# Optimization experiments

Measured on AMD Instinct MI355X. Metric: run time of the kernel, lower is better.

The kernel has to match this reference:

```python
"""Hybrid streaming-encoder block (Hymba-style parallel head groups).

One layer: x -> x + W_out( concat[ SGU(h) * silu(g_A), DiffAttn(h) * silu(g_B) ] ),
h = RMSNorm(x); then a final RMSNorm.
  head group A: gMLP spatial gating unit over 128-position blocks, 8 channel groups,
                block-causal at CHUNK=64 granularity inside each block.
  head group B: differential attention (two softmax maps, learned lambda, per-head
                RMSNorm, (1-lambda_init) scale), chunk-causal mask, T5 relative bias.
Inputs: x (BATCH, SEQ, D_MODEL) float32 plus parameters; output (BATCH, SEQ, D_MODEL).
"""
import math
import jax, jax.numpy as jnp
from jax import lax

D_MODEL = 2048
BATCH = 2
SEQ = 16384
DEPTH = 1

CHUNK = 64
D_MIX = D_MODEL
D_SGU = D_MIX // 2
D_ATT = D_MIX - D_SGU
SGU_GROUPS = 8
SGU_GROUP_DIM = D_SGU // SGU_GROUPS
SGU_BLOCK = 128
ATT_HEADS = 8
ATT_VDIM = D_ATT // ATT_HEADS
ATT_QKDIM = ATT_VDIM // 2
N_BUCKETS = 32
MAX_DISTANCE = 128
Q_BLOCK = 128
EPS = 1e-6
SPLITS = (D_SGU, 2 * D_SGU, 3 * D_SGU, 3 * D_SGU + D_ATT, 3 * D_SGU + 2 * D_ATT, 3 * D_SGU + 3 * D_ATT)
D_IN = 3 * D_SGU + 4 * D_ATT


def rms_norm(x, g):
    xf = x.astype(jnp.float32)
    y = xf * lax.rsqrt(jnp.mean(xf * xf, axis=-1, keepdims=True) + EPS)
    return (y * g.astype(jnp.float32)).astype(x.dtype)


def layer_norm(x, g, b):
    xf = x.astype(jnp.float32)
    mu = jnp.mean(xf, axis=-1, keepdims=True)
    xc = xf - mu
    y = xc * lax.rsqrt(jnp.mean(xc * xc, axis=-1, keepdims=True) + EPS)
    return (y * g.astype(jnp.float32) + b.astype(jnp.float32)).astype(x.dtype)


def t5_bucket(rel):
    nb = N_BUCKETS // 2
    max_exact = nb // 2
    side = jnp.where(rel > 0, nb, 0)
    n = jnp.abs(rel)
    nf = jnp.maximum(n, 1).astype(jnp.float32)
    large = max_exact + (jnp.log(nf / max_exact) / math.log(MAX_DISTANCE / max_exact)
                         * (nb - max_exact)).astype(jnp.int32)
    large = jnp.minimum(large, nb - 1)
    return side + jnp.where(n < max_exact, n, large)


def spatial_gating(u, v, ln_g, ln_b, w_s, b_s):
    B, S, _ = v.shape
    v = layer_norm(v, ln_g, ln_b)
    nblk = S // SGU_BLOCK
    vb = v.reshape(B, nblk, SGU_BLOCK, SGU_GROUPS, SGU_GROUP_DIM)
    t = jnp.arange(SGU_BLOCK)
    mask = (t[None, :] // CHUNK) <= (t[:, None] // CHUNK)
    w = jnp.where(mask[None], w_s, jnp.zeros((), w_s.dtype))
    mixed = jnp.einsum('gts,bnsgc->bntgc', w, vb) + b_s.T[None, None, :, :, None]
    return u * mixed.reshape(B, S, D_SGU)


def diff_attention(q, k, v, lam, rel_bias):
    B, S = q.shape[0], q.shape[1]
    nblk = S // Q_BLOCK
    scale = ATT_QKDIM ** -0.5
    kpos = jnp.arange(S, dtype=jnp.int32)
    kchunk = kpos // CHUNK
    qs = jnp.moveaxis(q.reshape(B, nblk, Q_BLOCK, ATT_HEADS, 2, ATT_QKDIM), 1, 0)
    neg = jnp.finfo(jnp.float32).min

    def one_block(args):
        i, qb = args
        qpos = i * Q_BLOCK + jnp.arange(Q_BLOCK, dtype=jnp.int32)
        rel = kpos[None, :] - qpos[:, None]
        bias = jnp.moveaxis(rel_bias[t5_bucket(rel)], -1, 0).astype(jnp.float32)
        allowed = kchunk[None, :] <= (qpos // CHUNK)[:, None]
        logits = jnp.einsum('bqhmd,bkhmd->bhmqk', qb, k).astype(jnp.float32) * scale
        logits = jnp.where(allowed, logits + bias[None, :, None], neg)
        p = jax.nn.softmax(logits, axis=-1)
        w = p[:, :, 0] - lam * p[:, :, 1]
        return jnp.einsum('bhqk,bkhd->bqhd', w.astype(v.dtype), v)

    out = lax.map(one_block, (jnp.arange(nblk, dtype=jnp.int32), qs))
    return jnp.moveaxis(out, 0, 1).reshape(B, S, ATT_HEADS, ATT_VDIM)


def setup_inputs(seed: int = 0) -> dict:
    key = jax.random.key(seed)
    ks = jax.random.split(key, 16)
    f = jnp.float32
    x = jax.random.normal(ks[0], (BATCH, SEQ, D_MODEL), f)
    norm_g = 1.0 + 0.02 * jax.random.normal(ks[1], (DEPTH, D_MODEL), f)
    w_in = jax.random.normal(ks[2], (DEPTH, D_MODEL, D_IN), f) * D_MODEL ** -0.5
    sgu_ln_g = 1.0 + 0.02 * jax.random.normal(ks[3], (DEPTH, D_SGU), f)
    sgu_ln_b = 0.02 * jax.random.normal(ks[4], (DEPTH, D_SGU), f)
    sgu_w = jax.random.normal(ks[5], (DEPTH, SGU_GROUPS, SGU_BLOCK, SGU_BLOCK), f) * SGU_BLOCK ** -0.5
    sgu_b = 1.0 + 0.1 * jax.random.normal(ks[6], (DEPTH, SGU_GROUPS, SGU_BLOCK), f)
    lambda_q1 = 0.1 * jax.random.normal(ks[7], (DEPTH, ATT_QKDIM), f)
    lambda_k1 = 0.1 * jax.random.normal(ks[8], (DEPTH, ATT_QKDIM), f)
    lambda_q2 = 0.1 * jax.random.normal(ks[9], (DEPTH, ATT_QKDIM), f)
    lambda_k2 = 0.1 * jax.random.normal(ks[10], (DEPTH, ATT_QKDIM), f)
    subln_g = 1.0 + 0.02 * jax.random.normal(ks[11], (DEPTH, ATT_VDIM), f)
    rel_bias = 0.5 * jax.random.normal(ks[12], (N_BUCKETS, ATT_HEADS), f)
    w_out = jax.random.normal(ks[13], (DEPTH, D_MIX, D_MODEL), f) * D_MIX ** -0.5
    final_g = 1.0 + 0.02 * jax.random.normal(ks[14], (D_MODEL,), f)
    return {"x": x, "norm_g": norm_g, "w_in": w_in, "sgu_ln_g": sgu_ln_g, "sgu_ln_b": sgu_ln_b,
            "sgu_w": sgu_w, "sgu_b": sgu_b, "lambda_q1": lambda_q1, "lambda_k1": lambda_k1,
            "lambda_q2": lambda_q2, "lambda_k2": lambda_k2, "subln_g": subln_g,
            "rel_bias": rel_bias, "w_out": w_out, "final_g": final_g}


def reference(x, norm_g, w_in, sgu_ln_g, sgu_ln_b, sgu_w, sgu_b, lambda_q1, lambda_k1,
              lambda_q2, lambda_k2, subln_g, rel_bias, w_out, final_g):
    B, S, _ = x.shape
    for l in range(DEPTH):
        lambda_init = 0.8 - 0.6 * math.exp(-0.3 * l)
        h = rms_norm(x, norm_g[l])
        z = jnp.einsum('bsd,de->bse', h, w_in[l])
        u, v, g_a, q, k, v_att, g_b = jnp.split(z, SPLITS, axis=-1)
        a_out = spatial_gating(jax.nn.gelu(u), jax.nn.gelu(v), sgu_ln_g[l], sgu_ln_b[l],
                               sgu_w[l], sgu_b[l])
        a_out = a_out * jax.nn.silu(g_a)
        lam = (jnp.exp(jnp.sum(lambda_q1[l].astype(jnp.float32) * lambda_k1[l].astype(jnp.float32)))
               - jnp.exp(jnp.sum(lambda_q2[l].astype(jnp.float32) * lambda_k2[l].astype(jnp.float32)))
               + lambda_init)
        q = q.reshape(B, S, ATT_HEADS, 2, ATT_QKDIM)
        k = k.reshape(B, S, ATT_HEADS, 2, ATT_QKDIM)
        v_att = v_att.reshape(B, S, ATT_HEADS, ATT_VDIM)
        o = diff_attention(q, k, v_att, lam, rel_bias)
        o = rms_norm(o, subln_g[l]) * (1.0 - lambda_init)
        b_out = o.reshape(B, S, D_ATT) * jax.nn.silu(g_b)
        y = jnp.concatenate([a_out, b_out], axis=-1)
        x = x + jnp.einsum('bse,ed->bsd', y, w_out[l])
    return rms_norm(x, final_g)
```

## Files before the change

kernel.hip:

```cpp
#include <hip/hip_runtime.h>
#include <hip/hip_cooperative_groups.h>
#include <cstdio>
#include <cstdint>
namespace cg = cooperative_groups;

#define DI __device__ __forceinline__
typedef unsigned short bf16_t;
using bf16x8 = __attribute__((ext_vector_type(8))) short;
using s16x4  = __attribute__((ext_vector_type(4))) short;
using f32x4  = __attribute__((ext_vector_type(4))) float;
using f32x16 = __attribute__((ext_vector_type(16))) float;
using u32x4  = __attribute__((ext_vector_type(4))) unsigned;
using u32x2  = __attribute__((ext_vector_type(2))) unsigned;
typedef short v4i16_t __attribute__((ext_vector_type(4)));
typedef __attribute__((address_space(3))) const char* lds_cptr;

constexpr int MTOK = 32768, SEQ = 16384, DM = 2048, DIN = 7168;
constexpr float EPS = 1e-6f;
constexpr float LOG2E = 1.4426950408889634f;
constexpr int NTHREADS = 512;
constexpr int LDS_BYTES = 131072;
#ifndef PHASE_MASK
#define PHASE_MASK 31
#endif
#ifndef PROBE_REP
#define PROBE_REP 0
#endif
#ifndef ATT_STAGGER
#define ATT_STAGGER 0
#endif

constexpr size_t SZ_H = (size_t)MTOK * DM * 2;
constexpr size_t SZ_WIN = (size_t)DIN * DM * 2;
constexpr size_t SZ_WOUT = (size_t)DM * DM * 2;
constexpr size_t SZ_SEG = (size_t)MTOK * 1024 * 2;
constexpr size_t WS_H = 0;
constexpr size_t WS_WIN = WS_H + SZ_H;
constexpr size_t WS_WOUT = WS_WIN + SZ_WIN;
constexpr size_t WS_U = WS_WOUT + SZ_WOUT;
constexpr size_t WS_GV = WS_U + SZ_SEG;
constexpr size_t WS_SGA = WS_GV + SZ_SEG;
constexpr size_t WS_SGB = WS_SGA + SZ_SEG;
constexpr size_t WS_Q = WS_SGB + SZ_SEG;
constexpr size_t WS_K = WS_Q + SZ_SEG;
constexpr size_t WS_V = WS_K + SZ_SEG;
constexpr size_t WS_Y = WS_V + SZ_SEG;
constexpr size_t WS_END = WS_Y + SZ_H;

struct Params {
    const float* in[15];
    float* out;
    char* ws;
};

typedef __bf16 bf16x2_t __attribute__((ext_vector_type(2)));
typedef float f32x2_t __attribute__((ext_vector_type(2)));
DI unsigned pk2(float lo, float hi) { f32x2_t v = {lo, hi}; bf16x2_t b = __builtin_convertvector(v, bf16x2_t); return __builtin_bit_cast(unsigned, b); }
DI float bflo(unsigned u) { return __uint_as_float(u << 16); }
DI float bfhi(unsigned u) { return __uint_as_float(u & 0xffff0000u); }
DI float wave_sum(float v) {
#pragma unroll
    for (int o = 1; o < 64; o <<= 1) v += __shfl_xor(v, o);
    return v;
}
DI float ex2(float x) { return __builtin_amdgcn_exp2f(x); }
DI int fresh_tid(int wid) { int z = 0; asm volatile("" : "+v"(z)); return wid * 64 + (int)__builtin_amdgcn_mbcnt_hi(~0u, __builtin_amdgcn_mbcnt_lo(~0u, (unsigned)z)); }
DI float gelu_f(float x) {
    const float c1 = 2.0f * 0.7978845608028654f * LOG2E, c2 = c1 * 0.044715f;
    const float z = x * (c1 + c2 * x * x);
    return x * __builtin_amdgcn_rcpf(1.0f + ex2(-z));
}
DI float silu_f(float x) { return x * __builtin_amdgcn_rcpf(1.0f + ex2(-x * LOG2E)); }
DI float swap_max(float m) { auto rr = __builtin_amdgcn_permlane32_swap(__float_as_uint(m), __float_as_uint(m), false, false); return __builtin_fmaxf(__uint_as_float(rr[0]), __uint_as_float(rr[1])); }
DI float swap_sum(float m) { auto rr = __builtin_amdgcn_permlane32_swap(__float_as_uint(m), __float_as_uint(m), false, false); return __uint_as_float(rr[0]) + __uint_as_float(rr[1]); }
DI s16x4 vtr(lds_cptr p) { return __builtin_bit_cast(s16x4, __builtin_amdgcn_ds_read_tr16_b64_v4i16((__attribute__((address_space(3))) v4i16_t*)p)); }
#define MFMA32(a, b, c) __builtin_amdgcn_mfma_f32_32x32x16_bf16((a), (b), (c), 0, 0, 0)
#define MFMA16(a, b, c) __builtin_amdgcn_mfma_f32_16x16x32_bf16((a), (b), (c), 0, 0, 0)

DI void p0_rmsnorm_rows(const float* x, const float* g, bf16_t* h, int gw, int nw, int lane) {
    for (int row = gw; row < MTOK; row += nw) {
        const f32x4* xr = (const f32x4*)(x + (size_t)row * DM) + lane;
        f32x4 v[8]; float s = 0.f;
#pragma unroll
        for (int j = 0; j < 8; ++j) { v[j] = xr[64 * j]; s += (v[j].x * v[j].x + v[j].y * v[j].y) + (v[j].z * v[j].z + v[j].w * v[j].w); }
        s = wave_sum(s);
        const float rstd = __builtin_amdgcn_rsqf(s * (1.0f / DM) + EPS);
        u32x2* o8 = (u32x2*)(h + (size_t)row * DM) + lane;
#pragma unroll
        for (int j = 0; j < 8; ++j) {
            const f32x4 gg = ((const f32x4*)g)[lane + 64 * j];
            u32x2 o; o.x = pk2(v[j].x * rstd * gg.x, v[j].y * rstd * gg.y); o.y = pk2(v[j].z * rstd * gg.z, v[j].w * rstd * gg.w);
            o8[64 * j] = o;
        }
    }
}
DI void p0_transpose_item(const float* W, int K, int N, bf16_t* WT, float* scr, int item, int lane) {
    const int nblk = N / 32, kb = item / nblk, nb = item % nblk, k0 = 64 * kb, n0 = 32 * nb;
#pragma unroll 8
    for (int i = 0; i < 32; ++i) { const int kk = 2 * i + (lane >> 5); scr[kk * 33 + (lane & 31)] = W[(size_t)(k0 + kk) * N + n0 + (lane & 31)]; }
    asm volatile("s_waitcnt vmcnt(0) lgkmcnt(0)" ::: "memory");
    const int c = lane & 7;
#pragma unroll
    for (int j = 0; j < 4; ++j) {
        const int n = (lane >> 3) + 8 * j; const float* s = scr + (8 * c) * 33 + n;
        u32x4 o; o.x = pk2(s[0], s[33]); o.y = pk2(s[66], s[99]); o.z = pk2(s[132], s[165]); o.w = pk2(s[198], s[231]);
        *(u32x4*)(WT + (size_t)(n0 + n) * K + k0 + 8 * c) = o;
    }
    asm volatile("s_waitcnt lgkmcnt(0)" ::: "memory");
}

constexpr int BM = 256, BK = 64, HALF = 128, HT = HALF * BK;
DI int lds_byte(int r, int c) { int st = (r >> 4) * 2 + (c >> 5), rr = r & 15, cc = c & 31, ob = rr * 64 + cc * 2; return st * 1024 + (ob ^ (((ob >> 9) & 1) << 5)); }
DI void stage_rc(int b, int& R, int& C) { int st = b / 1024, sb = b % 1024, swz = sb ^ (((sb >> 9) & 1) << 5); R = (st >> 1) * 16 + swz / 64; C = (st & 1) * 32 + (swz % 64) / 2; }

DI void tile_order(int L, int nM, int nN, int& pm, int& pn) {
    const int nwg = nM * nN; int wgid = L;
    { const int q = nwg / 8, r = nwg % 8, xcd = wgid % 8, off = wgid / 8; wgid = (xcd < r ? xcd * (q + 1) : r * (q + 1) + (xcd - r) * q) + off; }
    const int nig = 8 * nN, gid = wgid / nig, fm = gid * 8, gsz = (nM - fm) < 8 ? (nM - fm) : 8;
    pm = fm + ((wgid % nig) % gsz); pn = (wgid % nig) / gsz;
}

typedef __attribute__((address_space(3))) unsigned char* lds_ptr;
template <int EPI>
DI void gemm_epilogue(const f32x4 (&acc)[2][2][4][2], const int brow, const int bcol, const int wr, const int wc, const int fr, const int fq, const Params& p) {
    if (EPI == 0) {
        const int seg = bcol >> 10;
        bf16_t* segbase = (bf16_t*)(p.ws + (seg == 0 ? WS_U : seg == 1 ? WS_GV : seg == 2 ? WS_SGA : seg == 3 ? WS_Q : seg == 4 ? WS_K : seg == 5 ? WS_V : WS_SGB));
        const int c8 = (fq & 1) ? 16 + 4 * (fq - 1) : 4 * fq;
#pragma unroll
        for (int ai = 0; ai < 2; ++ai)
#pragma unroll
        for (int m = 0; m < 4; ++m) {
            const int row = brow + ai * HALF + wr * 64 + m * 16 + fr;
            const int bb = row >> 14, s = row & (SEQ - 1);
#pragma unroll
            for (int bj = 0; bj < 2; ++bj) {
                u32x2 og[2];
#pragma unroll
                for (int n = 0; n < 2; ++n) {
                    f32x4 v = acc[ai][bj][m][n];
                    if (seg == 1) { v.x = gelu_f(v.x); v.y = gelu_f(v.y); v.z = gelu_f(v.z); v.w = gelu_f(v.w); }
                    else if (seg == 3) { const float sc = 0.125f * LOG2E; v.x *= sc; v.y *= sc; v.z *= sc; v.w *= sc; }
                    og[n].x = pk2(v.x, v.y); og[n].y = pk2(v.z, v.w);
                }
                const auto rx = __builtin_amdgcn_permlane16_swap(og[0].x, og[1].x, false, false);
                const auto ry = __builtin_amdgcn_permlane16_swap(og[0].y, og[1].y, false, false);
                u32x4 o; o.x = rx[0]; o.y = ry[0]; o.z = rx[1]; o.w = ry[1];
                const int col = (bcol & 1023) + bj * HALF + wc * 32 + c8;
                size_t idx;
                if (seg <= 2 || seg == 6) idx = (size_t)row * 1024 + col;
                else if (seg == 3) { const int hh = col >> 7, mp = (col >> 6) & 1, d = col & 63;
                    idx = ((((size_t)((bb * 8 + hh) * 2 + mp) * (SEQ / 32) + (s >> 5)) * 4 + (d >> 4)) * 64 + (s & 31) + 32 * ((d >> 3) & 1)) * 8; }
                else if (seg == 4) { const int hh = col >> 7, mp = (col >> 6) & 1, d = col & 63;
                    idx = ((((size_t)(bb * 8 + hh) * 256 + (s >> 6)) * 2 + mp) * 8 + (d >> 3)) * 512 + (size_t)(s & 63) * 8; }
                else { const int hh = col >> 7, dv = col & 127;
                    idx = (((size_t)(bb * 8 + hh) * 256 + (s >> 6)) * 4 + (dv >> 5)) * 2048 + (size_t)(s & 63) * 32 + (dv & 31); }
                *(u32x4*)(segbase + idx) = o;
            }
            __builtin_amdgcn_sched_barrier(0);
        }
    } else {
        bf16_t* dl = (bf16_t*)(p.ws + WS_H);
        const int c8 = (fq & 1) ? 16 + 4 * (fq - 1) : 4 * fq;
#pragma unroll
        for (int ai = 0; ai < 2; ++ai)
#pragma unroll
        for (int m = 0; m < 4; ++m) {
            const int row = brow + ai * HALF + wr * 64 + m * 16 + fr;
#pragma unroll
            for (int bj = 0; bj < 2; ++bj) {
                u32x2 og[2];
#pragma unroll
                for (int n = 0; n < 2; ++n) { const f32x4 v = acc[ai][bj][m][n]; og[n].x = pk2(v.x, v.y); og[n].y = pk2(v.z, v.w); }
                const auto rx = __builtin_amdgcn_permlane16_swap(og[0].x, og[1].x, false, false);
                const auto ry = __builtin_amdgcn_permlane16_swap(og[0].y, og[1].y, false, false);
                u32x4 o; o.x = rx[0]; o.y = ry[0]; o.z = rx[1]; o.w = ry[1];
                const int col = bcol + bj * HALF + wc * 32 + c8;
                *(u32x4*)(dl + (size_t)row * DM + col) = o;
            }
        }
    }
}

template <int EPI>
DI void gemm_phase(lds_ptr lds, const bf16_t* __restrict__ Ag, const bf16_t* __restrict__ Btg, const int K, const int nM, const int nN, const int bid, const int G, const Params& p, const int wid0) {
    int tid_l = fresh_tid(wid0);
    const int tid = tid_l, wid = __builtin_amdgcn_readfirstlane(tid >> 6), lane = tid & 63, wr = wid >> 2, wc = wid & 3, fr = lane & 15, fq = lane >> 4;
    const int nt = K / BK, nunits = nM * nN;
    constexpr int HTB = HALF * BK * 2;
    unsigned voff[2];
#pragma unroll
    for (int i = 0; i < 2; ++i) { int R, C; stage_rc(tid * 16 + i * 8192, R, C); voff[i] = (unsigned)(R * K + C) * 2u; }
    const size_t kstep = (size_t)(BK * 2), hstep = (size_t)HALF * K * 2, tstep = 2 * hstep;
    const unsigned ldsw = (unsigned)wid * 1024u;
    const int aoff = lds_byte(wr * 64 + fr, fq * 8), boff = lds_byte(wc * 32 + fr, fq * 8);
#define SAo(b, h) (((b) * 2 + (h)) * HTB)
#define SBo(b, h) ((4 + (b) * 2 + (h)) * HTB)
#define STAGE(bufoff, gbase) do { _Pragma("unroll") for (int _i = 0; _i < 2; ++_i) \
        __builtin_amdgcn_global_load_lds((const __attribute__((address_space(1))) unsigned*)((const char*)(gbase) + voff[_i]), (__attribute__((address_space(3))) unsigned*)(lds + (bufoff) + ldsw + _i * 8192), 16, 0, 0); } while (0)
#define LDA(dst, b, h) do { _Pragma("unroll") for (int m = 0; m < 4; ++m) _Pragma("unroll") for (int k = 0; k < 2; ++k) dst[m][k] = *(const __attribute__((address_space(3))) bf16x8*)(lds + SAo(b, h) + aoff + m * 2048 + k * 1024); } while (0)
#define LDB(dst, b, h) do { _Pragma("unroll") for (int n = 0; n < 2; ++n) _Pragma("unroll") for (int k = 0; k < 2; ++k) dst[n][k] = *(const __attribute__((address_space(3))) bf16x8*)(lds + SBo(b, h) + boff + n * 2048 + k * 1024); } while (0)
#define MMA(ai, bj, At_, Bt_) do { __builtin_amdgcn_s_setprio(1); _Pragma("unroll") for (int m = 0; m < 4; ++m) _Pragma("unroll") for (int n = 0; n < 2; ++n) _Pragma("unroll") for (int k = 0; k < 2; ++k) \
        acc[ai][bj][m][n] = MFMA16(Bt_[n][k], At_[m][k], acc[ai][bj][m][n]); __builtin_amdgcn_s_setprio(0); } while (0)
#define WAIT_V(n) asm volatile("s_waitcnt vmcnt(" #n ")" ::: "memory")
#define WAIT_L(n) asm volatile("s_waitcnt lgkmcnt(" #n ")" ::: "memory")
#define BAR __builtin_amdgcn_s_barrier()
#define SCHED __builtin_amdgcn_sched_barrier(0)
    if (bid >= nunits) return;
    int ui = 0, cpm, cpn, npm = 0, npn = 0;
    tile_order(bid, nM, nN, cpm, cpn);
    f32x4 acc[2][2][4][2];
#pragma unroll
    for (int a = 0; a < 2; ++a)
#pragma unroll
        for (int b = 0; b < 2; ++b)
#pragma unroll
            for (int m = 0; m < 4; ++m)
#pragma unroll
                for (int n = 0; n < 2; ++n) acc[a][b][m][n] = (f32x4){0.f, 0.f, 0.f, 0.f};
    bf16x8 At[4][2], B0[2][2], B1[2][2];
    const char* cA = (const char*)Ag + (size_t)cpm * tstep; const char* cB = (const char*)Btg + (size_t)cpn * tstep;
    STAGE(SBo(0, 0), cB); STAGE(SAo(0, 0), cA); STAGE(SBo(0, 1), cB + hstep); STAGE(SAo(0, 1), cA + hstep);
    if (wr == 1) BAR;
    WAIT_V(4); BAR;
    STAGE(SBo(1, 0), cB + kstep); STAGE(SAo(1, 0), cA + kstep); STAGE(SBo(1, 1), cB + hstep + kstep);
    WAIT_V(6); BAR;
    for (;;) {
        const bool has_next = (ui + 1) * G + bid < nunits;
        if (has_next) tile_order((ui + 1) * G + bid, nM, nN, npm, npn);
        const char* nA = has_next ? (const char*)Ag + (size_t)npm * tstep : cA; const char* nB = has_next ? (const char*)Btg + (size_t)npn * tstep : cB;
        for (int t = 0; t < nt; t += 2) {
            const bool last = (t == nt - 2);
            const char* a1 = cA + (size_t)(t + 1) * kstep;
            const char* a2 = last ? nA : cA + (size_t)(t + 2) * kstep; const char* b2 = last ? nB : cB + (size_t)(t + 2) * kstep;
            const char* a3 = a2 + kstep; const char* b3 = b2 + kstep;
            LDB(B0, 0, 0); SCHED; LDA(At, 0, 0); STAGE(SAo(1, 1), a1 + hstep);
            WAIT_L(8); BAR; WAIT_L(0); MMA(0, 0, At, B0); BAR; SCHED;
            LDB(B1, 0, 1); STAGE(SBo(0, 0), b2);
            BAR; WAIT_L(0); MMA(0, 1, At, B1); BAR;
            LDA(At, 0, 1); STAGE(SAo(0, 0), a2);
            BAR; WAIT_L(0); MMA(1, 0, At, B0); BAR; SCHED;
            STAGE(SBo(0, 1), b2 + hstep);
            WAIT_V(6); BAR; MMA(1, 1, At, B1); BAR;
            LDB(B0, 1, 0); SCHED; LDA(At, 1, 0); STAGE(SAo(0, 1), a2 + hstep);
            WAIT_L(8); BAR; WAIT_L(0); MMA(0, 0, At, B0); BAR; SCHED;
            LDB(B1, 1, 1); STAGE(SBo(1, 0), b3);
            BAR; WAIT_L(0); MMA(0, 1, At, B1); BAR;
            LDA(At, 1, 1); STAGE(SAo(1, 0), a3);
            BAR; WAIT_L(0); MMA(1, 0, At, B0); BAR; SCHED;
            STAGE(SBo(1, 1), b3 + hstep);
            WAIT_V(6); BAR; MMA(1, 1, At, B1); BAR;
        }
        gemm_epilogue<EPI>(acc, cpm * BM, cpn * BM, wr, wc, fr, fq, p);
        if (!has_next) break;
#pragma unroll
        for (int a = 0; a < 2; ++a)
#pragma unroll
            for (int b = 0; b < 2; ++b)
#pragma unroll
                for (int m = 0; m < 4; ++m)
#pragma unroll
                    for (int n = 0; n < 2; ++n) acc[a][b][m][n] = (f32x4){0.f, 0.f, 0.f, 0.f};
        cpm = npm; cpn = npn; cA = nA; cB = nB; ++ui;
    }
    WAIT_V(0);
    if (wr == 0) BAR;
    BAR;
#undef SAo
#undef SBo
#undef STAGE
#undef LDA
#undef LDB
#undef MMA
}

DI void sgu_item(const Params& p, int item, char* lds, int tid, int lane, int wid) {
    const int r0 = item * 128, r32 = lane & 31, hi = lane >> 5;
    const bf16_t* GV = (const bf16_t*)(p.ws + WS_GV); const bf16_t* U = (const bf16_t*)(p.ws + WS_U); const bf16_t* SGA = (const bf16_t*)(p.ws + WS_SGA);
    bf16_t* Y = (bf16_t*)(p.ws + WS_Y);
    float* stats = (float*)(lds + 98304);
#pragma unroll 1
    for (int rb = 0; rb < 16; rb += 8) {
        u32x4 a[8], b2[8];
#pragma unroll
        for (int rr = 0; rr < 8; ++rr) { const u32x4* src = (const u32x4*)(GV + (size_t)(r0 + 16 * wid + rb + rr) * 1024); a[rr] = src[lane]; b2[rr] = src[lane + 64]; }
#pragma unroll
        for (int rr = 0; rr < 8; ++rr) {
            float s = 0.f, ss = 0.f;
#pragma unroll
            for (int e = 0; e < 4; ++e) { float f0 = bflo(a[rr][e]), f1 = bfhi(a[rr][e]), f2 = bflo(b2[rr][e]), f3 = bfhi(b2[rr][e]); s += (f0 + f1) + (f2 + f3); ss += (f0 * f0 + f1 * f1) + (f2 * f2 + f3 * f3); }
            s = wave_sum(s); ss = wave_sum(ss);
            if (lane == 0) { const float mean = s * (1.f / 1024.f); const float var = ss * (1.f / 1024.f) - mean * mean; stats[(16 * wid + rb + rr) * 2] = mean; stats[(16 * wid + rb + rr) * 2 + 1] = __builtin_amdgcn_rsqf(var + EPS); }
        }
    }
    __syncthreads();
    const float* lng = p.in[3]; const float* lnb = p.in[4]; const float* sw = p.in[5]; const float* sb = p.in[6];
    const int tb = wid & 3, ch = wid >> 2, t = tb * 32 + r32;
    for (int g = 0; g < 8; ++g) {
#pragma unroll
        for (int i = 0; i < 4; ++i) {
            const int q = tid + 512 * i, s = q >> 4, cc = q & 15;
            const u32x4 raw = *(const u32x4*)(GV + (size_t)(r0 + s) * 1024 + g * 128 + cc * 8);
            const float mean = stats[2 * s], rstd = stats[2 * s + 1];
            const f32x4 g0 = *(const f32x4*)(lng + g * 128 + cc * 8), g1 = *(const f32x4*)(lng + g * 128 + cc * 8 + 4);
            const f32x4 b0 = *(const f32x4*)(lnb + g * 128 + cc * 8), b1 = *(const f32x4*)(lnb + g * 128 + cc * 8 + 4);
            u32x4 o;
            o.x = pk2((bflo(raw.x) - mean) * rstd * g0.x + b0.x, (bfhi(raw.x) - mean) * rstd * g0.y + b0.y);
            o.y = pk2((bflo(raw.y) - mean) * rstd * g0.z + b0.z, (bfhi(raw.y) - mean) * rstd * g0.w + b0.w);
            o.z = pk2((bflo(raw.z) - mean) * rstd * g1.x + b1.x, (bfhi(raw.z) - mean) * rstd * g1.y + b1.y);
            o.w = pk2((bflo(raw.w) - mean) * rstd * g1.z + b1.z, (bfhi(raw.w) - mean) * rstd * g1.w + b1.w);
            *(u32x4*)(lds + (cc >> 2) * 8192 + s * 64 + (cc & 3) * 16) = o;
        }
        __syncthreads();
        f32x16 d[2]; d[0] = f32x16{}; d[1] = f32x16{};
        const float* wrow = sw + ((size_t)g * 128 + t) * 128;
        const lds_cptr vp = (lds_cptr)lds + ((lane >> 4) & 1) * 32 + (lane & 3) * 8 + ((lane & 15) >> 2) * 64;
#pragma unroll
        for (int ks = 0; ks < 8; ++ks) {
            const int s0 = 16 * ks + 8 * hi;
            f32x4 w0 = *(const f32x4*)(wrow + s0), w1 = *(const f32x4*)(wrow + s0 + 4);
            if ((s0 >> 6) > (t >> 6)) { w0 = f32x4{0.f, 0.f, 0.f, 0.f}; w1 = w0; }
            u32x4 wp; wp.x = pk2(w0.x, w0.y); wp.y = pk2(w0.z, w0.w); wp.z = pk2(w1.x, w1.y); wp.w = pk2(w1.z, w1.w);
            const bf16x8 wf = __builtin_bit_cast(bf16x8, wp);
#pragma unroll
            for (int cbi = 0; cbi < 2; ++cbi) {
                const int cb = 2 * ch + cbi;
                const s16x4 lo = vtr(vp + cb * 8192 + s0 * 64), hi4 = vtr(vp + cb * 8192 + (s0 + 4) * 64);
                const bf16x8 vf = __builtin_shufflevector(lo, hi4, 0, 1, 2, 3, 4, 5, 6, 7);
                d[cbi] = MFMA32(vf, wf, d[cbi]);
            }
            if (ks & 1) __builtin_amdgcn_sched_barrier(0);
        }
        const float bs = sb[g * 128 + t];
        char* stg = lds + 32768;
#pragma unroll
        for (int cbi = 0; cbi < 2; ++cbi)
#pragma unroll
        for (int ig = 0; ig < 4; ++ig) {
            const int cl = (2 * ch + cbi) * 32 + 8 * ig + 4 * hi;
            u32x2 o; o.x = pk2(d[cbi][4 * ig] + bs, d[cbi][4 * ig + 1] + bs); o.y = pk2(d[cbi][4 * ig + 2] + bs, d[cbi][4 * ig + 3] + bs);
            *(u32x2*)(stg + t * 272 + cl * 2) = o;
        }
        __syncthreads();
#pragma unroll
        for (int i = 0; i < 4; ++i) {
            const int q = tid + 512 * i, r = q >> 4, cc = q & 15;
            const u32x4 mx = *(const u32x4*)(stg + r * 272 + cc * 16);
            const size_t rw = (size_t)(r0 + r); const int c = g * 128 + cc * 8;
            const u32x4 uu = *(const u32x4*)(U + rw * 1024 + c), gg = *(const u32x4*)(SGA + rw * 1024 + c);
            u32x4 o;
            o.x = pk2(gelu_f(bflo(uu.x)) * bflo(mx.x) * silu_f(bflo(gg.x)), gelu_f(bfhi(uu.x)) * bfhi(mx.x) * silu_f(bfhi(gg.x)));
            o.y = pk2(gelu_f(bflo(uu.y)) * bflo(mx.y) * silu_f(bflo(gg.y)), gelu_f(bfhi(uu.y)) * bfhi(mx.y) * silu_f(bfhi(gg.y)));
            o.z = pk2(gelu_f(bflo(uu.z)) * bflo(mx.z) * silu_f(bflo(gg.z)), gelu_f(bfhi(uu.z)) * bfhi(mx.z) * silu_f(bfhi(gg.z)));
            o.w = pk2(gelu_f(bflo(uu.w)) * bflo(mx.w) * silu_f(bflo(gg.w)), gelu_f(bfhi(uu.w)) * bfhi(mx.w) * silu_f(bfhi(gg.w)));
            *(u32x4*)(Y + rw * 2048 + c) = o;
        }
    }
    __syncthreads();
}

DI int t5_bucket_dev(int rel) {
    const int side = rel > 0 ? 16 : 0; const int n = rel < 0 ? -rel : rel;
    int v;
    if (n < 8) v = n; else if (n < 12) v = 8; else if (n < 16) v = 9; else if (n < 23) v = 10; else if (n < 32) v = 11; else if (n < 46) v = 12; else if (n < 64) v = 13; else if (n < 91) v = 14; else v = 15;
    return side + v;
}

DI void attn_unit(const Params& p, int bh, int qb, char* lds, float lam, int tid, int lane, int wid, const bool build_tab) {
    const int h = bh & 7, b = bh >> 3;
    const int map = wid & 1, qblk = wid >> 1, r32 = lane & 31, hi = lane >> 5;
    const int NT = 2 * qb + 2, ntw = 2 * qb + 1 + (qblk >> 1);
    float* tab = (float*)(lds + 98304);
    const char* KGc = p.ws + WS_K + ((size_t)bh * 256 << 14) + tid * 16;
    const char* VGc = p.ws + WS_V + ((size_t)bh * 256 << 14) + tid * 16;
#define GLDS16(gp_, ldsoff_) do { unsigned sv_; asm volatile("s_mov_b32 %0, m0\n\ts_mov_b32 m0, %2\n\ts_nop 0\n\tglobal_load_lds_dwordx4 %1, off\n\ts_mov_b32 m0, %0" : "=&s"(sv_) : "v"(gp_), "s"(ldsoff_) : "memory"); } while (0)
#define GLOAD(t_, slotoff_) do { const char* kb_ = KGc + ((size_t)(t_) << 14); const char* vb_ = VGc + ((size_t)(t_) << 14); \
        const unsigned d_ = (unsigned)__builtin_amdgcn_readfirstlane((int)(ldsbase + (slotoff_) + wid * 1024)); \
        GLDS16(kb_, d_); GLDS16(kb_ + 8192, d_ + 8192u); GLDS16(vb_, d_ + 16384u); GLDS16(vb_ + 8192, d_ + 24576u); } while (0)
    const unsigned ldsbase = (unsigned)(uintptr_t)(__attribute__((address_space(3))) char*)lds;
#define SCHEDB() __builtin_amdgcn_sched_barrier(0)
    const int qrow0 = 128 * qb + 32 * qblk;
    bf16x8 qf[4];
    { const bf16_t* qblkp = (const bf16_t*)(p.ws + WS_Q) + (((size_t)(bh * 2 + map) * (SEQ / 32) + (qrow0 >> 5)) * 4 * 64 + lane) * 8;
#pragma unroll
      for (int d0 = 0; d0 < 4; ++d0) qf[d0] = *(const bf16x8*)(qblkp + d0 * 64 * 8); }
    GLOAD(0, 0);
    GLOAD(1, 32768);
    if (build_tab && tid < 320) { const float* rb = p.in[12]; const int rel = tid - 256; tab[tid] = rel < -128 ? 0.f : (rb[t5_bucket_dev(rel) * 8 + h] - rb[15 * 8 + h]) * LOG2E; }
    asm volatile("s_waitcnt vmcnt(0)" ::: "memory");
    __syncthreads();
    const bool grpB = wid >= 4;
    if (ATT_STAGGER && grpB) __builtin_amdgcn_s_barrier();
    f32x16 o[4]; o[0] = f32x16{}; o[1] = f32x16{}; o[2] = f32x16{}; o[3] = f32x16{};
    float l = 0.f, nm = 0.f;
    f32x16 cinit = f32x16{};
    int sc = 0, sn1 = 32768, sn2 = 65536;
#define LOADV(dst, ks_) do { _Pragma("unroll") for (int dvb = 0; dvb < 4; ++dvb) { dst[2 * dvb] = vtr(vp + dvb * 4096 + (ks_) * 1024); dst[2 * dvb + 1] = vtr(vp + dvb * 4096 + (ks_) * 1024 + 512); } } while (0)
#define MF4(src, pfrag) do { _Pragma("unroll") for (int dvb = 0; dvb < 4; ++dvb) { \
        const bf16x8 vf_ = __builtin_shufflevector(src[2 * dvb], src[2 * dvb + 1], 0, 1, 2, 3, 4, 5, 6, 7); o[dvb] = MFMA32(vf_, pfrag, o[dvb]); } } while (0)
#define MX3(a_, b_, c_) __builtin_fmaxf(__builtin_fmaxf((a_), (b_)), (c_))
    for (int t = 0; t < NT; ++t) {
        const bool act = t < ntw;
        const lds_cptr vp = (lds_cptr)lds + sc + 16384 + ((lane >> 4) & 1) * 32 + (lane & 3) * 8 + (4 * hi + ((lane & 15) >> 2)) * 64;
        bf16x8 pf[4]; s16x4 va[8], vb[8];
        if (act) {
            const lds_cptr kp = (lds_cptr)lds + sc + map * 8192 + hi * 1024 + r32 * 16;
            bf16x8 kf[8];
#pragma unroll
            for (int d0 = 0; d0 < 4; ++d0) {
                kf[2 * d0] = *(const __attribute__((address_space(3))) bf16x8*)(kp + d0 * 2048);
                kf[2 * d0 + 1] = *(const __attribute__((address_space(3))) bf16x8*)(kp + d0 * 2048 + 512);
            }
            f32x16 s0 = cinit, s1 = cinit;
#pragma unroll
            for (int d0 = 0; d0 < 4; ++d0) { s0 = MFMA32(kf[2 * d0], qf[d0], s0); s1 = MFMA32(kf[2 * d0 + 1], qf[d0], s1); }
            LOADV(va, 0);
            if (t >= 2 * qb - 2) {
                const float* tb = tab + (64 * t - (qrow0 + r32) + 256 + 4 * hi);
#pragma unroll
                for (int i = 0; i < 16; ++i) {
                    s0[i] += tb[(i & 3) + 8 * (i >> 2)];
                    s1[i] += tb[(i & 3) + 8 * (i >> 2) + 32];
                }
            }
            float mxa = MX3(s0[0], s0[1], s1[0]), mxb = MX3(s0[2], s0[3], s1[1]); mxa = MX3(mxa, s1[2], s1[3]);
#pragma unroll
            for (int r = 4; r < 16; r += 4) { mxa = MX3(mxa, s0[r], s0[r + 1]); mxb = MX3(mxb, s0[r + 2], s0[r + 3]); mxa = MX3(mxa, s1[r], s1[r + 1]); mxb = MX3(mxb, s1[r + 2], s1[r + 3]); }
            float mx = swap_max(__builtin_fmaxf(mxa, mxb));
            const bool first = (t == 0);
            if (first || __builtin_amdgcn_ballot_w64(mx > 8.0f) != 0ull) {
                const float dl = first ? mx : __builtin_fmaxf(mx, 0.f);
                const float f = first ? 1.0f : ex2(-dl);
                l *= f; nm -= dl;
#pragma unroll
                for (int i = 0; i < 16; ++i) { o[0][i] *= f; o[1][i] *= f; o[2][i] *= f; o[3][i] *= f; cinit[i] = nm; s0[i] -= dl; s1[i] -= dl; }
            }
            asm volatile("s_waitcnt vmcnt(0)" ::: "memory");
            if (t + 2 < NT) GLOAD(t + 2, sn2);
            float rs0 = 0.f, rs1 = 0.f;
#define EXPQ(S, lo_, RS, PF) do { _Pragma("unroll") for (int i = lo_; i < lo_ + 8; ++i) { S[i] = ex2(S[i]); RS += S[i]; } \
              u32x4 w_; w_.x = pk2(S[lo_], S[lo_ + 1]); w_.y = pk2(S[lo_ + 2], S[lo_ + 3]); w_.z = pk2(S[lo_ + 4], S[lo_ + 5]); w_.w = pk2(S[lo_ + 6], S[lo_ + 7]); PF = __builtin_bit_cast(bf16x8, w_); } while (0)
            EXPQ(s0, 0, rs0, pf[0]);
            LOADV(vb, 1);
            MF4(va, pf[0]);
            EXPQ(s0, 8, rs1, pf[1]);
            LOADV(va, 2);
            MF4(vb, pf[1]);
            EXPQ(s1, 0, rs0, pf[2]);
            LOADV(vb, 3);
            MF4(va, pf[2]);
            EXPQ(s1, 8, rs1, pf[3]);
            MF4(vb, pf[3]);
            l += rs0 + rs1;
#undef EXPQ
        } else {
            asm volatile("s_waitcnt vmcnt(0)" ::: "memory");
            if (t + 2 < NT) GLOAD(t + 2, sn2);
        }
        SCHEDB();
        __builtin_amdgcn_s_barrier();
        SCHEDB();
        { const int tmp = sc; sc = sn1; sn1 = sn2; sn2 = tmp; }
    }
#undef LOADV
#undef MF4
#undef MX3
    if (ATT_STAGGER && !grpB) __builtin_amdgcn_s_barrier();
    asm volatile("s_waitcnt vmcnt(0) lgkmcnt(0)" ::: "memory");
    __syncthreads();
#undef GLOAD
#undef SCHEDB
    const float lt = swap_sum(l);
    const float inv = __builtin_amdgcn_rcpf(lt);
    float* xch = (float*)lds + qblk * 4096;
    if (map == 1) {
        const float sc = inv * lam;
#pragma unroll
        for (int dvb = 0; dvb < 4; ++dvb)
#pragma unroll
        for (int i = 0; i < 16; ++i) xch[(dvb * 16 + i) * 64 + lane] = o[dvb][i] * sc;
    }
    __syncthreads();
    if (map == 0) {
        float ss = 0.f;
#pragma unroll
        for (int dvb = 0; dvb < 4; ++dvb)
#pragma unroll
        for (int i = 0; i < 16; ++i) { const float v = o[dvb][i] * inv - xch[(dvb * 16 + i) * 64 + lane]; o[dvb][i] = v; ss += v * v; }
        ss = swap_sum(ss);
        const float r = __builtin_amdgcn_rsqf(ss * (1.f / 128.f) + EPS) * 0.8f;
        asm volatile("s_waitcnt lgkmcnt(0)" ::: "memory");
        char* stg = (char*)xch;
#pragma unroll
        for (int dvb = 0; dvb < 4; ++dvb)
#pragma unroll
        for (int ig = 0; ig < 4; ++ig) {
            const int dv = 32 * dvb + 8 * ig + 4 * hi;
            u32x2 w; w.x = pk2(o[dvb][4 * ig] * r, o[dvb][4 * ig + 1] * r); w.y = pk2(o[dvb][4 * ig + 2] * r, o[dvb][4 * ig + 3] * r);
            *(u32x2*)(stg + r32 * 272 + dv * 2) = w;
        }
        asm volatile("s_waitcnt lgkmcnt(0)" ::: "memory");
        const float* sg = p.in[11];
        const bf16_t* SGB = (const bf16_t*)(p.ws + WS_SGB); bf16_t* Y = (bf16_t*)(p.ws + WS_Y);
#pragma unroll
        for (int k = 0; k < 8; ++k) {
            const int id = lane + 64 * k, q = id >> 4, c = id & 15;
            const u32x4 v = *(const u32x4*)(stg + q * 272 + c * 16);
            const size_t token = (size_t)b * SEQ + qrow0 + q; const int col = h * 128 + c * 8;
            const u32x4 gb = *(const u32x4*)(SGB + token * 1024 + col);
            const f32x4 g0 = *(const f32x4*)(sg + c * 8), g1 = *(const f32x4*)(sg + c * 8 + 4);
            u32x4 w;
            w.x = pk2(bflo(v.x) * g0.x * silu_f(bflo(gb.x)), bfhi(v.x) * g0.y * silu_f(bfhi(gb.x)));
            w.y = pk2(bflo(v.y) * g0.z * silu_f(bflo(gb.y)), bfhi(v.y) * g0.w * silu_f(bfhi(gb.y)));
            w.z = pk2(bflo(v.z) * g1.x * silu_f(bflo(gb.z)), bfhi(v.z) * g1.y * silu_f(bfhi(gb.z)));
            w.w = pk2(bflo(v.w) * g1.z * silu_f(bflo(gb.w)), bfhi(v.w) * g1.w * silu_f(bfhi(gb.w)));
            *(u32x4*)(Y + token * 2048 + 1024 + col) = w;
        }
    }
    __syncthreads();
}

DI void p4_final_rows(const float* x, const bf16_t* dl, float* out, const float* g, int gw, int nw, int lane) {
    for (int row = gw; row < MTOK; row += nw) {
        const f32x4* xr = (const f32x4*)(x + (size_t)row * DM) + lane;
        const u32x2* dr = (const u32x2*)(dl + (size_t)row * DM) + lane;
        f32x4 v[8]; float s = 0.f;
#pragma unroll
        for (int j = 0; j < 8; ++j) { const f32x4 xv = xr[64 * j]; const u32x2 d2 = dr[64 * j];
            v[j].x = xv.x + bflo(d2.x); v[j].y = xv.y + bfhi(d2.x); v[j].z = xv.z + bflo(d2.y); v[j].w = xv.w + bfhi(d2.y);
            s += (v[j].x * v[j].x + v[j].y * v[j].y) + (v[j].z * v[j].z + v[j].w * v[j].w); }
        s = wave_sum(s);
        const float rstd = __builtin_amdgcn_rsqf(s * (1.0f / DM) + EPS);
        f32x4* ow = (f32x4*)(out + (size_t)row * DM) + lane;
#pragma unroll
        for (int j = 0; j < 8; ++j) { const f32x4 gg = ((const f32x4*)g)[lane + 64 * j]; ow[64 * j] = v[j] * rstd * gg; }
    }
}

__global__ __launch_bounds__(NTHREADS, 2) void hymba_mega(Params p) {
    extern __shared__ __attribute__((aligned(16))) char lds[];
    cg::grid_group grid = cg::this_grid();
    const int tid = threadIdx.x, lane = tid & 63, wid = __builtin_amdgcn_readfirstlane(tid >> 6);
    const int bid = blockIdx.x, G = gridDim.x;
    const int gw = bid * 8 + wid, nw = G * 8;

    {
#if PROBE_REP == 1
    p0_rmsnorm_rows(p.in[0], p.in[1], (bf16_t*)(p.ws + WS_H), gw, nw, lane);
#endif
    p0_rmsnorm_rows(p.in[0], p.in[1], (bf16_t*)(p.ws + WS_H), gw, nw, lane);
    {
        float* scr = (float*)lds + wid * (64 * 33);
        const int n1 = (DM / 64) * (DIN / 32), n2 = (DM / 64) * (DM / 32);
        for (int it = gw; it < n1 + n2; it += nw) {
            if (it < n1) p0_transpose_item(p.in[2], DM, DIN, (bf16_t*)(p.ws + WS_WIN), scr, it, lane);
            else p0_transpose_item(p.in[13], DM, DM, (bf16_t*)(p.ws + WS_WOUT), scr, it - n1, lane);
        }
    }
    }
    grid.sync();

    {
#if PROBE_REP == 2
        gemm_phase<0>((lds_ptr)lds, (const bf16_t*)(p.ws + WS_H), (const bf16_t*)(p.ws + WS_WIN), DM, MTOK / BM, DIN / BM, bid, G, p, wid);
#endif
        gemm_phase<0>((lds_ptr)lds, (const bf16_t*)(p.ws + WS_H), (const bf16_t*)(p.ws + WS_WIN), DM, MTOK / BM, DIN / BM, bid, G, p, wid);
    }
    grid.sync();

    {
        int tid2 = fresh_tid(wid);
        const int tid = tid2, lane = tid & 63;
        for (int rep_ = 0; rep_ < (PROBE_REP == 3 ? 2 : 1); ++rep_)
        for (int item = bid; item < 256; item += G) sgu_item(p, item, lds, tid, lane, wid);
        const int tidA = fresh_tid(wid), laneA = tidA & 63;
        float lam;
        { const float a = wave_sum(p.in[7][laneA] * p.in[8][laneA]), c = wave_sum(p.in[9][laneA] * p.in[10][laneA]); lam = __uint_as_float(__builtin_amdgcn_readfirstlane(__float_as_uint(__expf(a) - __expf(c) + 0.2f))); }
        for (int rep_ = 0; rep_ < (PROBE_REP == 4 ? 2 : 1); ++rep_)
        for (int it = bid; it < 1024; it += G) {
            const int xcd = it & 7, rest = it >> 3;
            const int bh = xcd * 2 + (rest >> 6), j = rest & 63;
            attn_unit(p, bh, 127 - j, lds, lam, tidA, laneA, wid, true);
            attn_unit(p, bh, j, lds, lam, tidA, laneA, wid, false);
        }
    }
    grid.sync();

    {
#if PROBE_REP == 5
        gemm_phase<1>((lds_ptr)lds, (const bf16_t*)(p.ws + WS_Y), (const bf16_t*)(p.ws + WS_WOUT), DM, MTOK / BM, DM / BM, bid, G, p, wid);
#endif
        gemm_phase<1>((lds_ptr)lds, (const bf16_t*)(p.ws + WS_Y), (const bf16_t*)(p.ws + WS_WOUT), DM, MTOK / BM, DM / BM, bid, G, p, wid);
    }
    grid.sync();

    {
        const int t4 = fresh_tid(wid);
        p4_final_rows(p.in[0], (const bf16_t*)(p.ws + WS_H), p.out, p.in[14], bid * 8 + wid, nw, t4 & 63);
    }
}

extern "C" void kernel_launch(void* const* d_in, const int* in_sizes, int n_in, void* d_out, int out_size, void* d_ws, size_t ws_size, hipStream_t stream) {
    static int grid_blocks = 0;
    if (grid_blocks == 0) {
        if (n_in != 15 || ws_size < WS_END) { fprintf(stderr, "kernel_launch: unexpected n_in %d / ws_size %zu\n", n_in, ws_size); grid_blocks = -1; return; }
        int dev = 0, cus = 0, per_cu = 0;
        hipGetDevice(&dev);
        hipDeviceGetAttribute(&cus, hipDeviceAttributeMultiprocessorCount, dev);
        if (hipFuncSetAttribute((const void*)hymba_mega, hipFuncAttributeMaxDynamicSharedMemorySize, LDS_BYTES) != hipSuccess) fprintf(stderr, "kernel_launch: hipFuncSetAttribute failed\n");
        if (hipOccupancyMaxActiveBlocksPerMultiprocessor(&per_cu, (const void*)hymba_mega, NTHREADS, LDS_BYTES) != hipSuccess || per_cu < 1) { fprintf(stderr, "kernel_launch: occupancy query gave %d\n", per_cu); per_cu = 1; }
        (void)hipGetLastError();
        grid_blocks = cus * 1;
    }
    if (grid_blocks < 0) return;
    Params p{};
    for (int i = 0; i < 15; ++i) p.in[i] = (const float*)d_in[i];
    p.out = (float*)d_out; p.ws = (char*)d_ws;
    void* args[] = {&p};
    hipError_t e = hipLaunchCooperativeKernel((const void*)hymba_mega, dim3(grid_blocks), dim3(NTHREADS), args, LDS_BYTES, stream);
    if (e != hipSuccess) fprintf(stderr, "cooperative launch failed: %s (grid %d)\n", hipGetErrorString(e), grid_blocks);
}
```

Baseline: 3.236 ms.

## Fold gelu/silu into GEMM epilogue, row-major Q layout, nontemporal row I/O

Moves gelu(u) and silu of both gate segments out of the SGU and attention output stages and into the input-GEMM epilogue, so each value is activated once at write time rather than at every consumer read. It also stores Q row-major instead of in an MFMA-tiled layout, with a matching change to the attention Q load. It drops a scheduling barrier and unrolling in the epilogue to reduce register pressure. The RMSNorm row loads and stores gain nontemporal hints. Risks are a less coalesced Q fragment load and extra transcendental work sitting on the GEMM epilogue's critical path.

```diff
diff --git a/kernel.hip b/kernel.hip
--- a/kernel.hip
+++ b/kernel.hip
@@ -82,7 +82,7 @@
         const f32x4* xr = (const f32x4*)(x + (size_t)row * DM) + lane;
         f32x4 v[8]; float s = 0.f;
 #pragma unroll
-        for (int j = 0; j < 8; ++j) { v[j] = xr[64 * j]; s += (v[j].x * v[j].x + v[j].y * v[j].y) + (v[j].z * v[j].z + v[j].w * v[j].w); }
+        for (int j = 0; j < 8; ++j) { v[j] = __builtin_nontemporal_load(xr + 64 * j); s += (v[j].x * v[j].x + v[j].y * v[j].y) + (v[j].z * v[j].z + v[j].w * v[j].w); }
         s = wave_sum(s);
         const float rstd = __builtin_amdgcn_rsqf(s * (1.0f / DM) + EPS);
         u32x2* o8 = (u32x2*)(h + (size_t)row * DM) + lane;
@@ -127,7 +127,7 @@
         const int seg = bcol >> 10;
         bf16_t* segbase = (bf16_t*)(p.ws + (seg == 0 ? WS_U : seg == 1 ? WS_GV : seg == 2 ? WS_SGA : seg == 3 ? WS_Q : seg == 4 ? WS_K : seg == 5 ? WS_V : WS_SGB));
         const int c8 = (fq & 1) ? 16 + 4 * (fq - 1) : 4 * fq;
-#pragma unroll
+#pragma unroll 1
         for (int ai = 0; ai < 2; ++ai)
 #pragma unroll
         for (int m = 0; m < 4; ++m) {
@@ -138,8 +138,9 @@
                 u32x2 og[2];
 #pragma unroll
                 for (int n = 0; n < 2; ++n) {
-                    f32x4 v = acc[ai][bj][m][n];
-                    if (seg == 1) { v.x = gelu_f(v.x); v.y = gelu_f(v.y); v.z = gelu_f(v.z); v.w = gelu_f(v.w); }
+                    f32x4 v = ai == 0 ? acc[0][bj][m][n] : acc[1][bj][m][n];
+                    if (seg <= 1) { v.x = gelu_f(v.x); v.y = gelu_f(v.y); v.z = gelu_f(v.z); v.w = gelu_f(v.w); }
+                    else if (seg == 2 || seg == 6) { v.x = silu_f(v.x); v.y = silu_f(v.y); v.z = silu_f(v.z); v.w = silu_f(v.w); }
                     else if (seg == 3) { const float sc = 0.125f * LOG2E; v.x *= sc; v.y *= sc; v.z *= sc; v.w *= sc; }
                     og[n].x = pk2(v.x, v.y); og[n].y = pk2(v.z, v.w);
                 }
@@ -149,15 +150,13 @@
                 const int col = (bcol & 1023) + bj * HALF + wc * 32 + c8;
                 size_t idx;
                 if (seg <= 2 || seg == 6) idx = (size_t)row * 1024 + col;
-                else if (seg == 3) { const int hh = col >> 7, mp = (col >> 6) & 1, d = col & 63;
-                    idx = ((((size_t)((bb * 8 + hh) * 2 + mp) * (SEQ / 32) + (s >> 5)) * 4 + (d >> 4)) * 64 + (s & 31) + 32 * ((d >> 3) & 1)) * 8; }
+                else if (seg == 3) { const int hh = col >> 7, mp = (col >> 6) & 1, d = col & 63; idx = ((size_t)((bb * 8 + hh) * 2 + mp) * SEQ + s) * 64 + d; }
                 else if (seg == 4) { const int hh = col >> 7, mp = (col >> 6) & 1, d = col & 63;
                     idx = ((((size_t)(bb * 8 + hh) * 256 + (s >> 6)) * 2 + mp) * 8 + (d >> 3)) * 512 + (size_t)(s & 63) * 8; }
                 else { const int hh = col >> 7, dv = col & 127;
                     idx = (((size_t)(bb * 8 + hh) * 256 + (s >> 6)) * 4 + (dv >> 5)) * 2048 + (size_t)(s & 63) * 32 + (dv & 31); }
                 *(u32x4*)(segbase + idx) = o;
             }
-            __builtin_amdgcn_sched_barrier(0);
         }
     } else {
         bf16_t* dl = (bf16_t*)(p.ws + WS_H);
@@ -349,10 +348,10 @@
             const size_t rw = (size_t)(r0 + r); const int c = g * 128 + cc * 8;
             const u32x4 uu = *(const u32x4*)(U + rw * 1024 + c), gg = *(const u32x4*)(SGA + rw * 1024 + c);
             u32x4 o;
-            o.x = pk2(gelu_f(bflo(uu.x)) * bflo(mx.x) * silu_f(bflo(gg.x)), gelu_f(bfhi(uu.x)) * bfhi(mx.x) * silu_f(bfhi(gg.x)));
-            o.y = pk2(gelu_f(bflo(uu.y)) * bflo(mx.y) * silu_f(bflo(gg.y)), gelu_f(bfhi(uu.y)) * bfhi(mx.y) * silu_f(bfhi(gg.y)));
-            o.z = pk2(gelu_f(bflo(uu.z)) * bflo(mx.z) * silu_f(bflo(gg.z)), gelu_f(bfhi(uu.z)) * bfhi(mx.z) * silu_f(bfhi(gg.z)));
-            o.w = pk2(gelu_f(bflo(uu.w)) * bflo(mx.w) * silu_f(bflo(gg.w)), gelu_f(bfhi(uu.w)) * bfhi(mx.w) * silu_f(bfhi(gg.w)));
+            o.x = pk2(bflo(uu.x) * bflo(mx.x) * bflo(gg.x), bfhi(uu.x) * bfhi(mx.x) * bfhi(gg.x));
+            o.y = pk2(bflo(uu.y) * bflo(mx.y) * bflo(gg.y), bfhi(uu.y) * bfhi(mx.y) * bfhi(gg.y));
+            o.z = pk2(bflo(uu.z) * bflo(mx.z) * bflo(gg.z), bfhi(uu.z) * bfhi(mx.z) * bfhi(gg.z));
+            o.w = pk2(bflo(uu.w) * bflo(mx.w) * bflo(gg.w), bfhi(uu.w) * bfhi(mx.w) * bfhi(gg.w));
             *(u32x4*)(Y + rw * 2048 + c) = o;
         }
     }
@@ -381,9 +380,9 @@
 #define SCHEDB() __builtin_amdgcn_sched_barrier(0)
     const int qrow0 = 128 * qb + 32 * qblk;
     bf16x8 qf[4];
-    { const bf16_t* qblkp = (const bf16_t*)(p.ws + WS_Q) + (((size_t)(bh * 2 + map) * (SEQ / 32) + (qrow0 >> 5)) * 4 * 64 + lane) * 8;
-#pragma unroll
-      for (int d0 = 0; d0 < 4; ++d0) qf[d0] = *(const bf16x8*)(qblkp + d0 * 64 * 8); }
+    { const bf16_t* qrow = (const bf16_t*)(p.ws + WS_Q) + ((size_t)(bh * 2 + map) * SEQ + qrow0 + r32) * 64 + hi * 8;
+#pragma unroll
+      for (int d0 = 0; d0 < 4; ++d0) qf[d0] = *(const bf16x8*)(qrow + 16 * d0); }
     GLOAD(0, 0);
     GLOAD(1, 32768);
     if (build_tab && tid < 320) { const float* rb = p.in[12]; const int rel = tid - 256; tab[tid] = rel < -128 ? 0.f : (rb[t5_bucket_dev(rel) * 8 + h] - rb[15 * 8 + h]) * LOG2E; }
@@ -510,10 +509,10 @@
             const u32x4 gb = *(const u32x4*)(SGB + token * 1024 + col);
             const f32x4 g0 = *(const f32x4*)(sg + c * 8), g1 = *(const f32x4*)(sg + c * 8 + 4);
             u32x4 w;
-            w.x = pk2(bflo(v.x) * g0.x * silu_f(bflo(gb.x)), bfhi(v.x) * g0.y * silu_f(bfhi(gb.x)));
-            w.y = pk2(bflo(v.y) * g0.z * silu_f(bflo(gb.y)), bfhi(v.y) * g0.w * silu_f(bfhi(gb.y)));
-            w.z = pk2(bflo(v.z) * g1.x * silu_f(bflo(gb.z)), bfhi(v.z) * g1.y * silu_f(bfhi(gb.z)));
-            w.w = pk2(bflo(v.w) * g1.z * silu_f(bflo(gb.w)), bfhi(v.w) * g1.w * silu_f(bfhi(gb.w)));
+            w.x = pk2(bflo(v.x) * g0.x * bflo(gb.x), bfhi(v.x) * g0.y * bfhi(gb.x));
+            w.y = pk2(bflo(v.y) * g0.z * bflo(gb.y), bfhi(v.y) * g0.w * bfhi(gb.y));
+            w.z = pk2(bflo(v.z) * g1.x * bflo(gb.z), bfhi(v.z) * g1.y * bfhi(gb.z));
+            w.w = pk2(bflo(v.w) * g1.z * bflo(gb.w), bfhi(v.w) * g1.w * bfhi(gb.w));
             *(u32x4*)(Y + token * 2048 + 1024 + col) = w;
         }
     }
@@ -526,14 +525,14 @@
         const u32x2* dr = (const u32x2*)(dl + (size_t)row * DM) + lane;
         f32x4 v[8]; float s = 0.f;
 #pragma unroll
-        for (int j = 0; j < 8; ++j) { const f32x4 xv = xr[64 * j]; const u32x2 d2 = dr[64 * j];
+        for (int j = 0; j < 8; ++j) { const f32x4 xv = __builtin_nontemporal_load(xr + 64 * j); const u32x2 d2 = __builtin_nontemporal_load(dr + 64 * j);
             v[j].x = xv.x + bflo(d2.x); v[j].y = xv.y + bfhi(d2.x); v[j].z = xv.z + bflo(d2.y); v[j].w = xv.w + bfhi(d2.y);
             s += (v[j].x * v[j].x + v[j].y * v[j].y) + (v[j].z * v[j].z + v[j].w * v[j].w); }
         s = wave_sum(s);
         const float rstd = __builtin_amdgcn_rsqf(s * (1.0f / DM) + EPS);
         f32x4* ow = (f32x4*)(out + (size_t)row * DM) + lane;
 #pragma unroll
-        for (int j = 0; j < 8; ++j) { const f32x4 gg = ((const f32x4*)g)[lane + 64 * j]; ow[64 * j] = v[j] * rstd * gg; }
+        for (int j = 0; j < 8; ++j) { const f32x4 gg = ((const f32x4*)g)[lane + 64 * j]; __builtin_nontemporal_store(v[j] * rstd * gg, ow + 64 * j); }
     }
 }
 
```

Result: no change. 3.227 ms (-0.3%).
